# Performance work log

Hardware: AMD Instinct MI355X
Metric: run time of the kernel (lower is better)

The kernel has to match this reference:

```python
"""Two-layer hybrid decoder trunk (YOCO-style dual path).

Layer 0 (mixer A): DSA-style sparse attention. A lightweight token indexer scores every
causal key, each query keeps the top k = min(256, SEQ/4) keys, and attention runs over
the gathered keys only.
After layer 0 a single shared K/V (keys, values, MoBA block means) is produced from the
residual stream.
Layer 1 (mixer B): MoBA-style block-sparse attention over that shared K/V. Each query
keeps the top-3 fully-past blocks of 256 plus its own block, causal inside its own block.
Both mixers use QK-RMSNorm and a SiLU gate path of branch width. They share one
T5-style relative-position bias table.

Inputs : x (BATCH, SEQ, D_MODEL) float32 plus the parameters built in setup_inputs().
Output : (BATCH, SEQ, D_MODEL)
"""
import math
import jax, jax.numpy as jnp
from jax import lax
import numpy as np

D_MODEL = 1024
BATCH = 16
SEQ = 2048
DEPTH = 2

N_HEADS = 16
HEAD_DIM = D_MODEL // N_HEADS
N_KV_HEADS = 4
GROUP = N_HEADS // N_KV_HEADS
ATTN_WIDTH = N_HEADS * HEAD_DIM
KV_WIDTH = N_KV_HEADS * HEAD_DIM
IDX_HEADS = 8
IDX_DIM = 64
DSA_TOPK_MAX = 256
MOBA_BLOCK = 256
MOBA_TOPK = 3
REL_BUCKETS = 32
REL_MAX_DIST = 128
EPS = 1e-6
N_A_LAYERS = max(1, DEPTH // 2)
N_B_LAYERS = DEPTH - N_A_LAYERS
QBLK_A = 64
QBLK_B = 16
A_PARTS = [ATTN_WIDTH, KV_WIDTH, KV_WIDTH, ATTN_WIDTH, IDX_HEADS * IDX_DIM, IDX_HEADS, IDX_DIM]
A_COLS = sum(A_PARTS)
A_SPLITS = list(np.cumsum(A_PARTS)[:-1])


def rmsnorm(x, g):
    xf = x.astype(jnp.float32)
    y = xf * lax.rsqrt(jnp.mean(xf * xf, axis=-1, keepdims=True) + EPS)
    return (y * g.astype(jnp.float32)).astype(x.dtype)


def rel_bucket(dist):
    """T5 unidirectional bucket of causal distance t - s (int32)."""
    n = jnp.maximum(dist, 0)
    max_exact = REL_BUCKETS // 2
    nf = jnp.maximum(n, 1).astype(jnp.float32)
    large = max_exact + (jnp.log(nf / max_exact) / math.log(REL_MAX_DIST / max_exact)
                         * (REL_BUCKETS - max_exact)).astype(jnp.int32)
    large = jnp.minimum(large, REL_BUCKETS - 1)
    return jnp.where(n < max_exact, n, large)


def dsa_layer(x, norm_g, w_in, qn_g, kn_g, w_out, rel_bias):
    B, T, _ = x.shape
    h = rmsnorm(x, norm_g)
    q, k, v, gate, iq, iw, ik = jnp.split(h @ w_in, A_SPLITS, axis=-1)
    q = rmsnorm(q.reshape(B, T, N_KV_HEADS, GROUP, HEAD_DIM), qn_g)
    k = rmsnorm(k.reshape(B, T, N_KV_HEADS, HEAD_DIM), kn_g)
    v = v.reshape(B, T, N_KV_HEADS, HEAD_DIM)
    iq = iq.reshape(B, T, IDX_HEADS, IDX_DIM)
    iw = iw * IDX_HEADS ** -0.5
    topk = min(DSA_TOPK_MAX, T // 4)
    nblk = T // QBLK_A
    spos = jnp.arange(T)
    bidx = jnp.arange(B)[:, None, None]

    def block(i):
        t0 = i * QBLK_A
        qb = lax.dynamic_slice_in_dim(q, t0, QBLK_A, axis=1)
        iqb = lax.dynamic_slice_in_dim(iq, t0, QBLK_A, axis=1)
        iwb = lax.dynamic_slice_in_dim(iw, t0, QBLK_A, axis=1)
        tpos = t0 + jnp.arange(QBLK_A)
        causal = spos[None, :] <= tpos[:, None]
        isc = jnp.einsum('bqhd,bsd->bqhs', iqb, ik) * IDX_DIM ** -0.5
        iscore = jnp.einsum('bqh,bqhs->bqs', iwb, jax.nn.relu(isc)).astype(jnp.float32)
        iscore = jnp.where(causal[None], iscore, -jnp.inf)
        _, sel = lax.top_k(iscore, topk)
        valid = sel <= tpos[None, :, None]
        ks = k[bidx, sel]
        vs = v[bidx, sel]
        logits = jnp.einsum('bqgjd,bqkgd->bqgjk', qb, ks).astype(jnp.float32) * HEAD_DIM ** -0.5
        bias = rel_bias[rel_bucket(tpos[None, :, None] - sel)]
        bias = bias.reshape(B, QBLK_A, topk, N_KV_HEADS, GROUP).transpose(0, 1, 3, 4, 2)
        logits = jnp.where(valid[:, :, None, None, :], logits + bias.astype(jnp.float32), -jnp.inf)
        p = jax.nn.softmax(logits, axis=-1).astype(vs.dtype)
        o = jnp.einsum('bqgjk,bqkgd->bqgjd', p, vs)
        return o.reshape(B, QBLK_A, ATTN_WIDTH)

    o = lax.map(block, jnp.arange(nblk))
    o = o.transpose(1, 0, 2, 3).reshape(B, T, ATTN_WIDTH)
    return x + (o * jax.nn.silu(gate)) @ w_out


def shared_kv(x, norm_g, w_kv, kn_g):
    """Shared K/V for all mixer-B layers, as block-major keys/values and block means."""
    B, T, _ = x.shape
    h = rmsnorm(x, norm_g)
    k, v = jnp.split(h @ w_kv, 2, axis=-1)
    k = rmsnorm(k.reshape(B, T, N_KV_HEADS, HEAD_DIM), kn_g)
    v = v.reshape(B, T, N_KV_HEADS, HEAD_DIM)
    nb = -(-T // MOBA_BLOCK)
    pad = nb * MOBA_BLOCK - T
    kp = jnp.pad(k, ((0, 0), (0, pad), (0, 0), (0, 0)))
    vp = jnp.pad(v, ((0, 0), (0, pad), (0, 0), (0, 0)))
    kb = kp.reshape(B, nb, MOBA_BLOCK, N_KV_HEADS, HEAD_DIM).transpose(0, 3, 1, 2, 4)
    vb = vp.reshape(B, nb, MOBA_BLOCK, N_KV_HEADS, HEAD_DIM).transpose(0, 3, 1, 2, 4)
    counts = jnp.minimum(T - jnp.arange(nb) * MOBA_BLOCK, MOBA_BLOCK).astype(kb.dtype)
    kmean = kb.sum(axis=3) / counts[None, None, :, None]
    return kb, vb, kmean


def moba_layer(x, norm_g, w_in, qn_g, w_out, rel_bias, kb, vb, kmean):
    B, T, _ = x.shape
    h = rmsnorm(x, norm_g)
    q, gate = jnp.split(h @ w_in, 2, axis=-1)
    q = rmsnorm(q.reshape(B, T, N_KV_HEADS, GROUP, HEAD_DIM), qn_g)
    nb = kb.shape[2]
    nsel = min(MOBA_TOPK, nb - 1)
    bias_g = rel_bias.reshape(REL_BUCKETS, N_KV_HEADS, GROUP).transpose(1, 0, 2)
    r = jnp.arange(MOBA_BLOCK)
    bidx = jnp.arange(B)[:, None, None, None]
    gidx = jnp.arange(N_KV_HEADS)[None, None, :, None]
    nblk = T // QBLK_B

    def block(i):
        t0 = i * QBLK_B
        own = t0 // MOBA_BLOCK
        qb = lax.dynamic_slice_in_dim(q, t0, QBLK_B, axis=1)
        tpos = t0 + jnp.arange(QBLK_B)
        own_blk = jnp.full((B, QBLK_B, N_KV_HEADS, 1), own, dtype=jnp.int32)
        own_ok = jnp.ones((B, QBLK_B, N_KV_HEADS, 1), dtype=bool)
        if nsel > 0:
            gs = jnp.einsum('bqgjd,bgnd->bqgn', qb, kmean).astype(jnp.float32)
            gs = jnp.where(jnp.arange(nb) < own, gs, -jnp.inf)
            gv, sel = lax.top_k(gs, nsel)
            blocks = jnp.concatenate([sel.astype(jnp.int32), own_blk], axis=-1)
            ok = jnp.concatenate([jnp.isfinite(gv), own_ok], axis=-1)
        else:
            blocks, ok = own_blk, own_ok
        S = blocks.shape[-1]
        ks = kb[bidx, gidx, blocks]
        vs = vb[bidx, gidx, blocks]
        kpos = blocks[..., None] * MOBA_BLOCK + r
        mask = ok[..., None] & (kpos <= tpos[None, :, None, None, None])
        logits = jnp.einsum('bqgjd,bqgsrd->bqgjsr', qb, ks).astype(jnp.float32) * HEAD_DIM ** -0.5
        bucket = rel_bucket(tpos[None, :, None, None, None] - kpos)
        bias = bias_g[gidx[..., None], bucket]
        bias = jnp.moveaxis(bias, -1, 3).astype(jnp.float32)
        logits = jnp.where(mask[:, :, :, None], logits + bias, -jnp.inf)
        logits = logits.reshape(B, QBLK_B, N_KV_HEADS, GROUP, S * MOBA_BLOCK)
        p = jax.nn.softmax(logits, axis=-1).astype(vs.dtype)
        p = p.reshape(B, QBLK_B, N_KV_HEADS, GROUP, S, MOBA_BLOCK)
        o = jnp.einsum('bqgjsr,bqgsrd->bqgjd', p, vs)
        return o.reshape(B, QBLK_B, ATTN_WIDTH)

    o = lax.map(block, jnp.arange(nblk))
    o = o.transpose(1, 0, 2, 3).reshape(B, T, ATTN_WIDTH)
    return x + (o * jax.nn.silu(gate)) @ w_out


def setup_inputs(seed: int = 0) -> dict:
    key = jax.random.key(seed)
    ks = jax.random.split(key, 16)
    f32 = jnp.float32

    def nrm(k, shape, scale):
        return jax.random.normal(k, shape, f32) * scale

    def gain(k, shape):
        return 1.0 + 0.02 * jax.random.normal(k, shape, f32)

    return {
        "x": jax.random.normal(ks[0], (BATCH, SEQ, D_MODEL), f32),
        "norm_a_g": gain(ks[1], (N_A_LAYERS, D_MODEL)),
        "w_in_a": nrm(ks[2], (N_A_LAYERS, D_MODEL, A_COLS), D_MODEL ** -0.5),
        "qn_a_g": gain(ks[3], (N_A_LAYERS, HEAD_DIM)),
        "kn_a_g": gain(ks[4], (N_A_LAYERS, HEAD_DIM)),
        "w_out_a": nrm(ks[5], (N_A_LAYERS, ATTN_WIDTH, D_MODEL), ATTN_WIDTH ** -0.5),
        "rel_bias": nrm(ks[6], (REL_BUCKETS, N_HEADS), 0.5),
        "norm_kv_g": gain(ks[7], (D_MODEL,)),
        "w_kv": nrm(ks[8], (D_MODEL, 2 * KV_WIDTH), D_MODEL ** -0.5),
        "kn_b_g": gain(ks[9], (HEAD_DIM,)),
        "norm_b_g": gain(ks[10], (N_B_LAYERS, D_MODEL)),
        "w_in_b": nrm(ks[11], (N_B_LAYERS, D_MODEL, 2 * ATTN_WIDTH), D_MODEL ** -0.5),
        "qn_b_g": gain(ks[12], (N_B_LAYERS, HEAD_DIM)),
        "w_out_b": nrm(ks[13], (N_B_LAYERS, ATTN_WIDTH, D_MODEL), ATTN_WIDTH ** -0.5),
    }


def reference(x, norm_a_g, w_in_a, qn_a_g, kn_a_g, w_out_a, rel_bias, norm_kv_g, w_kv,
              kn_b_g, norm_b_g, w_in_b, qn_b_g, w_out_b):
    h = x
    kb = vb = kmean = None
    for layer in range(DEPTH):
        if layer < N_A_LAYERS:
            h = dsa_layer(h, norm_a_g[layer], w_in_a[layer], qn_a_g[layer], kn_a_g[layer],
                          w_out_a[layer], rel_bias)
            if layer == N_A_LAYERS - 1:
                kb, vb, kmean = shared_kv(h, norm_kv_g, w_kv, kn_b_g)
        else:
            j = layer - N_A_LAYERS
            h = moba_layer(h, norm_b_g[j], w_in_b[j], qn_b_g[j], w_out_b[j], rel_bias,
                           kb, vb, kmean)
    return h
```

## Files before the change

kernel.hip:

```cpp
#include <hip/hip_runtime.h>
#include <hip/hip_cooperative_groups.h>
#include <cstdio>
#include <cstdint>
__device__ __forceinline__ int lane_id_hw() { unsigned z = 0u; asm volatile("" : "+v"(z)); return (int)__builtin_amdgcn_mbcnt_hi(~0u, __builtin_amdgcn_mbcnt_lo(~0u, z)); }
namespace pg8 {
#define PG8_LAS __attribute__((address_space(3)))
typedef unsigned short bf16_t;
typedef short bf16x8 __attribute__((ext_vector_type(8)));
typedef float f32x4 __attribute__((ext_vector_type(4)));
typedef unsigned u32x4 __attribute__((ext_vector_type(4)));
constexpr int BM = 256, BK = 64, HALF = 128, HTB = HALF * BK * 2  , STAGE_BYTES = 8 * HTB, NXCD = 8, WGM = 8;

__host__ __device__ __forceinline__ int lds_byte(int r, int c) { const int st = (r >> 4) * 2 + (c >> 5), rr = r & 15, cc = c & 31, ob = rr * 64 + cc * 2; return st * 1024 + (ob ^ (((ob >> 9) & 1) << 5)); }
__host__ __device__ __forceinline__ void stage_rc(int b, int& R, int& C) { const int st = b / 1024, sb = b % 1024, swz = sb ^ (((sb >> 9) & 1) << 5); R = (st >> 1) * 16 + swz / 64; C = (st & 1) * 32 + (swz % 64) / 2; }
__host__ __device__ __forceinline__ int perm32(int rho) { const int n = rho >> 4, i = rho & 15; return 8 * (i >> 2) + 4 * n + (i & 3); }

struct Unit { int pm, pn; };
struct Gemm { const bf16_t* A; const bf16_t* Bt; int M, N, K; };

struct StaticOrder {
    int nM, nN, nwg, G, c;
    __host__ __device__ void init(int M, int N, int G_, int c_) { nM = M / BM; nN = N / BM; nwg = nM * nN; G = G_; c = c_; }
    __host__ __device__ bool next(int i, Unit& u) const {
        const long L = (long)i * G + c; if (L >= nwg) return false;
// ... 244 lines not shown
            const unsigned og = xb_add(&bar[XB_TOP], 1u);
            const unsigned tg = og / nx;
            if (og + 1u == (tg + 1u) * nx) xb_add(&bar[XB_TOPGEN], 1u);
            else XB_SPIN(xb_ld(&bar[XB_TOPGEN]) == tg, bar);
            }
            if (nx == 1u) (void)__hip_atomic_fetch_add(&bar[XB_XGEN(b.x)], 1u, __ATOMIC_RELAXED, __HIP_MEMORY_SCOPE_AGENT);
            __builtin_amdgcn_fence(__ATOMIC_ACQUIRE, "agent");
            if (nx > 1u) xb_add(&bar[XB_XGEN(b.x)], 1u);
            asm volatile("s_waitcnt vmcnt(0)" ::: "memory");
        } else {
            XB_SPIN(xb_ld(&bar[XB_XGEN(b.x)]) == gen, bar);
            __builtin_amdgcn_fence(__ATOMIC_ACQUIRE, "agent");
            asm volatile("s_waitcnt vmcnt(0)" ::: "memory");
        }
    }
    __syncthreads();
}

DI int slot_of(int gc) { const int u = gc & 255; return (gc & ~255) + 128 * ((u >> 5) & 1) + 32 * (u >> 6) + 16 * ((u >> 2) & 1) + 4 * ((u >> 3) & 3) + (u & 3); }

typedef pg8::f32x4 accq;
DI int pi32(int r) { return (r & ~12) | ((r & 4) << 1) | ((r & 8) >> 1); }
DI size_t kv_tile_elem(int row) { return (size_t)(row >> 5) * 16384; }
DI bf16* k_piece(bf16* KV, int row, int g, int bj, int fq) {
  return KV + kv_tile_elem(row) + (size_t)(((g * 4 + 2 * bj + (fq >> 1)) * 64 + (fq & 1) * 32 + pi32(row & 31)) * 8);
}
struct OrderR : pg8::StaticOrder {
  const float* rv; unsigned ldsb; int wv; mutable int k;
  DI void a_ready(const pg8::Unit& u) const {
    if (wv == 0) { const float* src = rv + (size_t)u.pm * 256 + lane_id_hw() * 4; unsigned keep; const unsigned dst = (unsigned)__builtin_amdgcn_readfirstlane((int)(ldsb + (unsigned)(k & 1) * 1024u));
      asm volatile("s_mov_b32 %0, m0\n\ts_mov_b32 m0, %2\n\ts_nop 0\n\tglobal_load_lds_dwordx4 %1, off\n\ts_mov_b32 m0, %0\n\ts_nop 0" : "=&s"(keep) : "v"(src), "s"(dst) : "memory"); }
    ++k;
  }
};
struct OrderS : pg8::StaticOrder {
  const float* sv; unsigned ldsb; int wv; mutable int k;
  DI void a_ready(const pg8::Unit& u) const {
    if (wv == 0) { const char* src = (const char*)(sv + (size_t)u.pm * 1024) + lane_id_hw() * 16; const unsigned dst0 = ldsb + (unsigned)(k & 1) * 4096u;
#pragma unroll
      for (int i = 0; i < 4; ++i) { unsigned keep; const unsigned d_ = (unsigned)__builtin_amdgcn_readfirstlane((int)(dst0 + (unsigned)i * 1024u)); const char* p_ = src + i * 1024;
        asm volatile("s_mov_b32 %0, m0\n\ts_mov_b32 m0, %2\n\ts_nop 0\n\tglobal_load_lds_dwordx4 %1, off\n\ts_mov_b32 m0, %0\n\ts_nop 0" : "=&s"(keep) : "v"(p_), "s"(d_) : "memory"); } }
    ++k;
  }
};
DI void load_gain(float (&gv)[2][2][4], const float* g, int fq, float sc) {
#pragma unroll
// ... 34 lines not shown
  static constexpr bool PERM = false, AFTER_DRAIN = false;
  bf16 *Q, *KV, *SG, *IQ, *IK; float* IW; const float *qn_g, *kn_g; const LAS float* rl; mutable int k;
  DI void operator()(const accq (&acc)[2][2][4][2], const pg8::Unit& u, int wr, int wc, int fr, int fq) const {
    const int pn = u.pn, row0 = u.pm * 256 + wr * 64 + fr; const LAS float* rinv = rl + (k & 1) * 256 - u.pm * 256; ++k;
    if (pn <= 4) {
      float gv[2][2][4]; load_gain(gv, pn < 4 ? qn_g : kn_g, fq, pn < 4 ? C2 : 1.0f);
#pragma unroll
      for (int ai = 0; ai < 2; ++ai)
#pragma unroll
        for (int m = 0; m < 4; ++m) { const int row = row0 + 128 * ai + 16 * m; const float ri = rinv[row];
          float v[2][2][4]; float ss = 0.f;
#pragma unroll
          for (int bj = 0; bj < 2; ++bj)
#pragma unroll
            for (int n = 0; n < 2; ++n)
#pragma unroll
              for (int e = 0; e < 4; ++e) { v[bj][n][e] = acc[ai][bj][m][n][e] * ri; ss += v[bj][n][e] * v[bj][n][e]; }
          ss += __shfl_xor(ss, 16); ss += __shfl_xor(ss, 32);
          const float rn = rsqrtf(ss * (1.0f / 64.0f) + EPS);
#pragma unroll
          for (int bj = 0; bj < 2; ++bj) {
            u32x4 w; w.x = cvtpk(v[bj][0][0] * rn * gv[bj][0][0], v[bj][0][1] * rn * gv[bj][0][1]); w.y = cvtpk(v[bj][0][2] * rn * gv[bj][0][2], v[bj][0][3] * rn * gv[bj][0][3]);
            w.z = cvtpk(v[bj][1][0] * rn * gv[bj][1][0], v[bj][1][1] * rn * gv[bj][1][1]); w.w = cvtpk(v[bj][1][2] * rn * gv[bj][1][2], v[bj][1][3] * rn * gv[bj][1][3]);
            bf16* dst = pn < 4 ? Q + (size_t)row * 1024 + (4 * pn + wc) * 64 + 8 * fq + 32 * bj : k_piece(KV, row, wc, bj, fq);
            *(u32x4*)dst = w; } }
    } else if (pn == 5) {
#pragma unroll
      for (int ai = 0; ai < 2; ++ai)
#pragma unroll
        for (int m = 0; m < 4; ++m) { const int row = row0 + 128 * ai + 16 * m; v_store_scaled(acc, ai, m, KV, row, wc, fq, rinv[row]); }
    } else if (pn <= 9) {
#pragma unroll
      for (int ai = 0; ai < 2; ++ai)
#pragma unroll
        for (int m = 0; m < 4; ++m) { const int row = row0 + 128 * ai + 16 * m; plain_store<1>(acc, ai, m, rinv[row], SG + (size_t)row * 1024 + 256 * (pn - 6) + 64 * wc + 8 * fq); }
    } else if (pn <= 11) {
#pragma unroll
      for (int ai = 0; ai < 2; ++ai)
#pragma unroll
        for (int m = 0; m < 4; ++m) { const int row = row0 + 128 * ai + 16 * m; plain_store<0>(acc, ai, m, 0.125f * rinv[row], IQ + (size_t)row * 512 + 256 * (pn - 10) + 64 * wc + 8 * fq); }
    } else {
      if (wc == 0) {
#pragma unroll
        for (int ai = 0; ai < 2; ++ai)
#pragma unroll
          for (int m = 0; m < 4; ++m) { const int row = row0 + 128 * ai + 16 * m; const float sc = rinv[row];
#pragma unroll
// ... 25 lines not shown
        for (int n = 0; n < 2; ++n)
#pragma unroll
          for (int e = 0; e < 4; ++e) cs[bj][n][e] = 0.f;
#pragma unroll
      for (int ai = 0; ai < 2; ++ai)
#pragma unroll
        for (int m = 0; m < 4; ++m) { const int row = row0 + 128 * ai + 16 * m; const float ri = RINV2(row);
          float v[2][2][4]; float ss = 0.f;
#pragma unroll
          for (int bj = 0; bj < 2; ++bj)
#pragma unroll
            for (int n = 0; n < 2; ++n)
#pragma unroll
              for (int e = 0; e < 4; ++e) { v[bj][n][e] = acc[ai][bj][m][n][e] * ri; ss += v[bj][n][e] * v[bj][n][e]; }
          ss += __shfl_xor(ss, 16); ss += __shfl_xor(ss, 32);
          const float rn = rsqrtf(ss * (1.0f / 64.0f) + EPS);
#pragma unroll
          for (int bj = 0; bj < 2; ++bj) {
#pragma unroll
            for (int n = 0; n < 2; ++n)
#pragma unroll
              for (int e = 0; e < 4; ++e) { v[bj][n][e] = v[bj][n][e] * rn * gv[bj][n][e]; cs[bj][n][e] += v[bj][n][e]; }
            u32x4 w; w.x = cvtpk(v[bj][0][0], v[bj][0][1]); w.y = cvtpk(v[bj][0][2], v[bj][0][3]); w.z = cvtpk(v[bj][1][0], v[bj][1][1]); w.w = cvtpk(v[bj][1][2], v[bj][1][3]);
            bf16* dst = pn != 0 ? Q + (size_t)row * 1024 + (4 * (pn - 2) + wc) * 64 + 8 * fq + 32 * bj : k_piece(KV, row, wc, bj, fq);
            *(u32x4*)dst = w; } }
      if (pn == 0) {
        float* km = KM + ((size_t)((u.pm >> 3) * 4 + wc) * 8 + (u.pm & 7)) * 64 + 8 * fq;
#pragma unroll
        for (int bj = 0; bj < 2; ++bj)
#pragma unroll
          for (int n = 0; n < 2; ++n)
#pragma unroll
            for (int e = 0; e < 4; ++e) { float t = cs[bj][n][e]; t += __shfl_xor(t, 1); t += __shfl_xor(t, 2); t += __shfl_xor(t, 4); t += __shfl_xor(t, 8);
              if (fr == 0) atomicAdd(km + 32 * bj + 4 * n + e, t * (1.0f / 256.0f)); }
      }
    } else if (pn == 1) {
#pragma unroll
      for (int ai = 0; ai < 2; ++ai)
#pragma unroll
        for (int m = 0; m < 4; ++m) { const int row = row0 + 128 * ai + 16 * m; const float ri = RINV2(row);
          v_store_scaled(acc, ai, m, KV, row, wc, fq, ri); }
    } else {
#pragma unroll
      for (int ai = 0; ai < 2; ++ai)
#pragma unroll
        for (int m = 0; m < 4; ++m) { const int row = row0 + 128 * ai + 16 * m; plain_store<1>(acc, ai, m, RINV2(row), SG + (size_t)row * 1024 + 256 * (pn - 6) + 64 * wc + 8 * fq); }
    }
  }
};
DI void unpack8(const u32x4 w, float (&f)[8]) { f[0] = bflo(w.x); f[1] = bfhi(w.x); f[2] = bflo(w.y); f[3] = bfhi(w.y); f[4] = bflo(w.z); f[5] = bfhi(w.z); f[6] = bflo(w.w); f[7] = bfhi(w.w); }
struct EpiRes {
  static constexpr bool PERM = false, AFTER_DRAIN = false;
  const bf16* res; float* out; LAS unsigned char* stg0;
  DI void operator()(const accq (&acc)[2][2][4][2], const pg8::Unit& u, int wr, int wc, int fr, int fq) const {
    const int row0 = u.pm * 256 + wr * 64 + fr, col0 = u.pn * 256 + 64 * wc + 8 * fq; LAS unsigned char* stg = stg0 + (wr * 4 + wc) * 2304; const int lane = fq * 16 + fr, r8 = lane >> 3, p8 = lane & 7;
#pragma unroll
    for (int ai = 0; ai < 2; ++ai)
#pragma unroll
      for (int m = 0; m < 4; ++m) { const size_t off = (size_t)(row0 + 128 * ai + 16 * m) * 1024 + col0;
#pragma unroll
        for (int bj = 0; bj < 2; ++bj) { float f[8]; unpack8(*(const u32x4*)(res + off + 32 * bj), f);
          f32x4 o0 = acc[ai][bj][m][0], o1 = acc[ai][bj][m][1];
          o0.x += f[0]; o0.y += f[1]; o0.z += f[2]; o0.w += f[3]; o1.x += f[4]; o1.y += f[5]; o1.z += f[6]; o1.w += f[7];
          *(LAS f32x4*)(stg + fr * 144 + fq * 32) = o0; *(LAS f32x4*)(stg + fr * 144 + fq * 32 + 16) = o1;
          asm volatile("" ::: "memory");
          const f32x4 a = *(const LAS f32x4*)(stg + r8 * 144 + p8 * 16), b = *(const LAS f32x4*)(stg + (r8 + 8) * 144 + p8 * 16);
          float* ob = out + (size_t)(row0 - fr + 128 * ai + 16 * m) * 1024 + u.pn * 256 + 64 * wc + 32 * bj + 4 * p8;
          __builtin_nontemporal_store(a, (f32x4*)(ob + (size_t)r8 * 1024)); __builtin_nontemporal_store(b, (f32x4*)(ob + (size_t)(r8 + 8) * 1024));
          asm volatile("" ::: "memory"); } }
  }
};
struct EpiRes2 {
  static constexpr bool PERM = false, AFTER_DRAIN = false;
  bf16* xh; float* ssq4; LAS float* part;
  DI void operator()(const accq (&acc)[2][2][4][2], const pg8::Unit& u, int wr, int wc, int fr, int fq) const {
    const int row0 = u.pm * 256 + wr * 64 + fr, col0 = u.pn * 256 + 64 * wc + 8 * fq;
#pragma unroll
    for (int ai = 0; ai < 2; ++ai)
#pragma unroll
      for (int m = 0; m < 4; ++m) { const int row = row0 + 128 * ai + 16 * m; const size_t off = (size_t)row * 1024 + col0; float ss = 0.f;
#pragma unroll
        for (int bj = 0; bj < 2; ++bj) { float f[8]; unpack8(*(const u32x4*)(xh + off + 32 * bj), f);
#pragma unroll
          for (int n = 0; n < 2; ++n)
#pragma unroll
            for (int e = 0; e < 4; ++e) { f[4 * n + e] += acc[ai][bj][m][n][e]; ss += f[4 * n + e] * f[4 * n + e]; }
          u32x4 w; w.x = cvtpk(f[0], f[1]); w.y = cvtpk(f[2], f[3]); w.z = cvtpk(f[4], f[5]); w.w = cvtpk(f[6], f[7]);
          *(u32x4*)(xh + off + 32 * bj) = w; }
        ss += __shfl_xor(ss, 16); ss += __shfl_xor(ss, 32);
        if (fq == 0) part[wc * 256 + (row - u.pm * 256)] = ss; }
    asm volatile("s_waitcnt lgkmcnt(0)" ::: "memory"); __builtin_amdgcn_s_barrier();
    const int t = (wr * 4 + wc) * 64 + fq * 16 + fr;
    if (t < 256) ssq4[(size_t)(u.pm * 256 + t) * 4 + u.pn] = (part[t] + part[256 + t]) + (part[512 + t] + part[768 + t]);
  }
};
DI int srccol_A(int gc) { if (gc < 3072) return gc; if (gc < 3136) return 3080 + (gc - 3072); if (gc < 3144) return 3072 + (gc - 3136); return -1; }
DI void trans_item(const float* W, int Ns, const float* gk, bf16* Wt, int item, int nblk, int kindA, LAS float* scr, int lane) {
  const int kb = item / nblk, nb = item % nblk, k0 = 64 * kb, gc0 = 32 * nb;
  const int n = lane & 31, gc = gc0 + n; const int sc = kindA ? srccol_A(gc) : gc;
  const int c = lane & 7;
  float v[32];
  const float* wp = W + (size_t)(k0 + (lane >> 5)) * Ns + (sc >= 0 ? sc : 0);
#pragma unroll
  for (int i = 0; i < 32; ++i) v[i] = __builtin_nontemporal_load(wp + (size_t)(2 * i) * Ns);
  f32x4 g0 = {1.f, 1.f, 1.f, 1.f}, g1 = {1.f, 1.f, 1.f, 1.f};
// ... 79 lines not shown
    const float lt = l[j] + __shfl_xor(l[j], 32); const float inv = 1.0f / lt;
#pragma unroll
    for (int dt = 0; dt < 2; ++dt)
#pragma unroll
      for (int a = 0; a < 4; ++a) {
        f32x4 v; v.x = O[j][dt][4 * a + 0] * inv; v.y = O[j][dt][4 * a + 1] * inv; v.z = O[j][dt][4 * a + 2] * inv; v.w = O[j][dt][4 * a + 3] * inv;
        *(LAS f32x4*)(wb + (wt ^ ((8 * dt + 2 * a) << 4))) = v;
      }
    asm volatile("" ::: "memory");
#pragma unroll
    for (int i = 0; i < 4; ++i) {
      const int x0 = rt ^ ((i & 1) << 7);
      const f32x4 a0 = *(const LAS f32x4*)(rb + i * 2048 + x0), a1 = *(const LAS f32x4*)(rb + i * 2048 + (x0 ^ 16));
      const u32x4 g = sg[j][i]; u32x4 w;
      w.x = cvtpk(a0.x * bflo(g.x), a0.y * bfhi(g.x)); w.y = cvtpk(a0.z * bflo(g.y), a0.w * bfhi(g.y));
      w.z = cvtpk(a1.x * bflo(g.z), a1.y * bfhi(g.z)); w.w = cvtpk(a1.z * bflo(g.w), a1.w * bfhi(g.w));
      *(u32x4*)(OG + goff + (size_t)i * 8192 + j * 64) = w;
    }
    asm volatile("" ::: "memory");
  }
}
DI void build_btab(LAS unsigned char* lds, const float* rel_bias, int tid_) {
  LAS float* bt = (LAS float*)(lds + L_BTAB);
  for (int i = tid_; i < 16 * 192; i += 512) { const int h = i / 192, dist = i % 192 - 31;
    bt[i] = dist < 0 ? -INFINITY : (dist < 128 ? (rel_bias[(int)BKT[dist] * 16 + h] - rel_bias[31 * 16 + h]) * LOG2E : 0.f); }
}
DI unsigned causal16(int q, int hi) { unsigned m = 0;
#pragma unroll
  for (int r = 0; r < 16; ++r) m |= (kidx(r, hi) <= q) ? (1u << r) : 0u;
  return m; }

DI void dsa_unit(LAS unsigned char* lds, const Ptrs& P, int b, int qt, int wave_) {
  int tid = wave_ * 64 + lane_id_hw(); asm volatile("" : "+v"(tid));
  const int lane = tid & 63, w = __builtin_amdgcn_readfirstlane(tid >> 6), q = lane & 31, hi = lane >> 5;
  const int t0 = 32 * qt, nkt = qt + 1; const size_t rowb = (size_t)b * SEQ;
  LAS unsigned short* maskl = (LAS unsigned short*)(lds + L_MASK);
  bf16x8 qf[2][4];
#pragma unroll
  for (int j = 0; j < 2; ++j)
#pragma unroll
    for (int s = 0; s < 4; ++s) qf[j][s] = *(const bf16x8*)(P.Q + (rowb + t0 + q) * 1024 + (2 * w + j) * 64 + 16 * s + 8 * hi);
  __syncthreads();
  if (qt >= 8) {
    const bf16* ikb = P.IK + (size_t)(b * 64) * 2048 + lane * 8;
    bf16x8 ikc[4], ikn[4];
#pragma unroll
    for (int s = 0; s < 4; ++s) ikc[s] = *(const bf16x8*)(ikb + (size_t)w * 2048 + 512 * s);
    LAS float* wl = (LAS float*)(lds + L_HIST);
    { f32x4 wv = {0.f, 0.f, 0.f, 0.f}; if (tid < 64) wv = *(const f32x4*)(P.IW + (rowb + t0) * 8 + tid * 4);
      const int row = tid >> 4, ch = tid & 15; const u32x4* src = (const u32x4*)(P.IQ + (rowb + t0 + row) * 512);
#pragma unroll
      for (int c = 0; c < 4; ++c) *(LAS u32x4*)(lds + L_IQ + row * IQ_STRIDE + (ch + 16 * c) * 16) = __builtin_nontemporal_load(src + ch + 16 * c);
      if (tid < 64) *(LAS f32x4*)(wl + tid * 4) = wv; }
    __syncthreads();
    unsigned pl[4][16];
#pragma unroll
    for (int B = 0; B < 4; ++B) {
#pragma unroll
      for (int h2 = 0; h2 < 2; ++h2) {
        const int kt = w + 8 * (2 * B + h2);
        if (2 * B + h2 < 7) { const int ktn = (kt + 8 < nkt) ? kt + 8 : w;
#pragma unroll
          for (int s = 0; s < 4; ++s) ikn[s] = *(const bf16x8*)(ikb + (size_t)ktn * 2048 + 512 * s); }
        float sc[16];
        if (2 * B + h2 == 0 || kt < nkt) {
#pragma unroll
          for (int s = 0; s < 4; ++s) asm volatile("" : "+v"(ikc[s]));
#pragma unroll
          for (int r = 0; r < 16; ++r) sc[r] = 0.f;
#pragma unroll 2
          for (int hd = 0; hd < 8; ++hd) {
            f32x16 c;
#pragma unroll
            for (int r = 0; r < 16; ++r) c[r] = 0.f;
#pragma unroll
            for (int s = 0; s < 4; ++s) { const bf16x8 bq = *(const LAS bf16x8*)(lds + L_IQ + q * IQ_STRIDE + (hd * 64 + 16 * s + 8 * hi) * 2); c = MFMA32(ikc[s], bq, c); }
            const float wh = wl[q * 8 + hd];
#pragma unroll
            for (int r = 0; r < 16; ++r) { const int ci_ = __builtin_bit_cast(int, (float)c[r]); sc[r] += wh * __builtin_bit_cast(float, ci_ > 0 ? ci_ : 0); asm("" : "+v"(sc[r])); }
          }
          if (kt == qt) {
#pragma unroll
            for (int r = 0; r < 16; ++r) if (kidx(r, hi) > q) sc[r] = -INFINITY;
          }
        } else {
#pragma unroll
          for (int r = 0; r < 16; ++r) sc[r] = -INFINITY;
        }
#pragma unroll
        for (int v = 0; v < 16; ++v) {
          if (h2 == 0) pl[B][v] = __builtin_bit_cast(unsigned, __builtin_amdgcn_cvt_pkrtz(sc[v], 0.f));
          else pl[B][v] |= __builtin_bit_cast(unsigned, __builtin_amdgcn_cvt_pkrtz(0.f, sc[v]));
        }
#pragma unroll
        for (int s = 0; s < 4; ++s) ikc[s] = ikn[s];
      }
#pragma unroll
      for (int v = 0; v < 16; ++v) { const unsigned u = pl[B][v]; pl[B][v] = u ^ (((u >> 15) & 0x00010001u) * 0x7FFFu); }
#define TR_STAGE(J, MJ) _Pragma("unroll") for (int k = 0; k < 16; ++k) if ((k & (J)) == 0) { const unsigned t = ((pl[B][k] >> (J)) ^ pl[B][k + (J)]) & (MJ); pl[B][k + (J)] ^= t; pl[B][k] ^= t << (J); }
      TR_STAGE(8, 0x00FF00FFu) TR_STAGE(4, 0x0F0F0F0Fu) TR_STAGE(2, 0x33333333u) TR_STAGE(1, 0x55555555u)
#undef TR_STAGE
      pl[B][15] = ~pl[B][15];
#pragma unroll
      for (int v = 0; v < 16; ++v) asm volatile("" : "+v"(pl[B][v]));
      __builtin_amdgcn_sched_barrier(0);
    }
    LAS unsigned* cb = (LAS unsigned*)(lds + L_HIST + 32 * 257 * 4);
    if (tid < 64) cb[tid] = 0u;
    __syncthreads();
    unsigned mm[4] = {0xFFFFFFFFu, 0xFFFFFFFFu, 0xFFFFFFFFu, 0xFFFFFFFFu}, gt[4] = {0u, 0u, 0u, 0u}, Gtot = 0u, prev0 = 0u, prev1 = 0u;
#pragma unroll
    for (int bit = 15; bit >= 0; --bit) {
      unsigned t4[4]; unsigned cnt = 0u;
#pragma unroll
      for (int B = 0; B < 4; ++B) { t4[B] = mm[B] & pl[B][bit]; cnt += (unsigned)__builtin_popcount(t4[B]); }
      LAS unsigned* cw = cb + ((bit & 1) ? 32 : 0) + q;
      __hip_atomic_fetch_add(cw, cnt, __ATOMIC_RELAXED, __HIP_MEMORY_SCOPE_WORKGROUP);
      __syncthreads();
      const unsigned run = *cw; unsigned tot;
      if (bit & 1) { tot = run - prev1; prev1 = run; } else { tot = run - prev0; prev0 = run; }
      const bool acc1 = (Gtot + tot) >= 256u;
#pragma unroll
      for (int B = 0; B < 4; ++B) { if (acc1) mm[B] = t4[B]; else { gt[B] |= t4[B]; mm[B] ^= t4[B]; } }
      if (!acc1) Gtot += tot;
    }
    LAS unsigned short* tm = (LAS unsigned short*)(lds + L_HIST + 1024); LAS unsigned short* pf = (LAS unsigned short*)(lds + L_HIST + 1024 + 8192);
#pragma unroll
    for (int B = 0; B < 4; ++B) {
      tm[((w + 8 * (2 * B)) * 32 + q) * 2 + hi] = (unsigned short)(mm[B] & 0xFFFFu);
      tm[((w + 8 * (2 * B + 1)) * 32 + q) * 2 + hi] = (unsigned short)(mm[B] >> 16);
    }
    __syncthreads();
#pragma unroll
    for (int e = 0; e < 4; ++e) {
      const int qq = 4 * w + e;
      const unsigned c = (unsigned)__builtin_popcount(((const LAS unsigned*)tm)[lane * 32 + qq]);
      unsigned incl = c;
#pragma unroll
      for (int o = 1; o < 64; o <<= 1) { const unsigned t = __shfl_up(incl, o); if (lane >= o) incl += t; }
      pf[lane * 32 + qq] = (unsigned short)(incl - c);
    }
    __syncthreads();
    { const unsigned need = 256u - Gtot;
#pragma unroll
      for (int B = 0; B < 4; ++B) {
        unsigned sel = gt[B];
#pragma unroll
        for (int h2 = 0; h2 < 2; ++h2) {
          const unsigned t16 = (mm[B] >> (16 * h2)) & 0xFFFFu;
          if (t16) {
            const int kt = w + 8 * (2 * B + h2);
            const unsigned pair = ((const LAS unsigned*)tm)[kt * 32 + q], base = pf[kt * 32 + q];
            const unsigned c0 = (unsigned)__builtin_popcount(pair & 0xFFu), c1 = (unsigned)__builtin_popcount(pair & 0xFF0000u), c2 = (unsigned)__builtin_popcount(pair & 0xFF00u);
            const unsigned offL = base + (hi ? c0 : 0u), offH = base + (hi ? c0 + c1 + c2 : c0 + c1);
            unsigned rem = t16;
            while (rem) { const int pos = __builtin_ctz(rem); rem &= rem - 1u;
              const unsigned below = (unsigned)__builtin_popcount(t16 & ((1u << pos) - 1u) & (pos >= 8 ? 0xFF00u : 0xFFu));
              if ((pos >= 8 ? offH : offL) + below < need) sel |= 1u << (pos + 16 * h2); }
          }
        }
        if (w + 8 * (2 * B) < nkt) maskl[(w + 8 * (2 * B)) * 64 + lane] = (unsigned short)(sel & 0xFFFFu);
        if (w + 8 * (2 * B + 1) < nkt) maskl[(w + 8 * (2 * B + 1)) * 64 + lane] = (unsigned short)(sel >> 16);
      } }
// ... 35 lines not shown
    kv_wait(vB);
    if (kt + 1 >= nkt) break;
    k_dma(TSRC(kt + 3), voff, kring + 4096u); v_load(vA, TSRC(kt + 2) + 16384, voff);
    if (qt - (kt + 1) <= 4) add_bias(cB, bt0, (t0 + q) - (32 * (kt + 1) + 8 * hi));
    { const unsigned m16 = maskl[(kt + 1) * 64 + lane];
      qk_tile(cA, kl, qf); sm_pv<0>(O, l, cB, vB, m16); }
    kv_wait(vA);
    if (kt + 2 >= nkt) break;
  }
#undef TSRC
  { int tid2 = lane_id_hw(); asm volatile("" : "+v"(tid2)); const int lane2 = tid2 & 63;
    attn_store(O, l, P.SG, P.OG, rowb + t0, 2 * w, ringp, lane2); }
}

DI void moba_unit(LAS unsigned char* lds, const Ptrs& P, int b, int qt, int wave_) {
  int tid = wave_ * 64 + lane_id_hw(); asm volatile("" : "+v"(tid));
  const int lane = tid & 63, w = __builtin_amdgcn_readfirstlane(tid >> 6), q = lane & 31, hi = lane >> 5;
  const int t0 = 32 * qt, ob = qt >> 3; const size_t rowb = (size_t)b * SEQ;
  LAS unsigned char* selm = lds + L_SELM; LAS unsigned* blkw = (LAS unsigned*)(lds + L_BLK);
  bf16x8 qf[2][4];
#pragma unroll
  for (int j = 0; j < 2; ++j)
#pragma unroll
    for (int s = 0; s < 4; ++s) qf[j][s] = *(const bf16x8*)(P.Q + (rowb + t0 + q) * 1024 + (2 * w + j) * 64 + 16 * s + 8 * hi);
  __syncthreads();
  if (tid == 0) blkw[0] = 0u;
  __syncthreads();
  if (ob > 0) {
    const int qq = tid & 31, gg = (tid >> 5) & 3, part = tid >> 7;
    float gs[7];
#pragma unroll
    for (int n = 0; n < 7; ++n) gs[n] = 0.f;
    const bf16* qp = P.Q + (rowb + t0 + qq) * 1024 + gg * 256 + part * 16;
#pragma unroll
    for (int c = 0; c < 2; ++c) {
      float qs[8];
#pragma unroll
      for (int e = 0; e < 8; ++e) qs[e] = 0.f;
#pragma unroll
      for (int j = 0; j < 4; ++j) { const u32x4 v = *(const u32x4*)(qp + j * 64 + c * 8);
        qs[0] += bflo(v.x); qs[1] += bfhi(v.x); qs[2] += bflo(v.y); qs[3] += bfhi(v.y); qs[4] += bflo(v.z); qs[5] += bfhi(v.z); qs[6] += bflo(v.w); qs[7] += bfhi(v.w); }
#pragma unroll
      for (int n = 0; n < 7; ++n) if (n < ob) { const f32x4* km = (const f32x4*)(P.KM + ((size_t)(b * 4 + gg) * 8 + n) * 64 + part * 16 + c * 8); const f32x4 k0 = km[0], k1 = km[1];
        gs[n] += (qs[0] * k0.x + qs[1] * k0.y + qs[2] * k0.z + qs[3] * k0.w) + (qs[4] * k1.x + qs[5] * k1.y + qs[6] * k1.z + qs[7] * k1.w); }
    }
    LAS float* gp = (LAS float*)lds + (size_t)(part * 128 + gg * 32 + qq) * 8;
#pragma unroll
    for (int n = 0; n < 7; ++n) gp[n] = gs[n];
  }
  __syncthreads();
  if (tid < 128) {
    const int qq = tid & 31, gg = tid >> 5; unsigned sel = 0;
    if (ob > 0) {
      float gs[7]; const LAS float* gp = (const LAS float*)lds + (size_t)(gg * 32 + qq) * 8;
#pragma unroll
      for (int n = 0; n < 7; ++n) gs[n] = (n < ob) ? ((gp[n] + gp[1024 + n]) + (gp[2048 + n] + gp[3072 + n])) : -INFINITY;
#pragma unroll
      for (int n = 0; n < 7; ++n) { if (n < ob) { int rank = 0;
#pragma unroll
          for (int m = 0; m < 7; ++m) if (m != n && m < ob) rank += ((gs[m] > gs[n]) || (gs[m] == gs[n] && m < n)) ? 1 : 0;
          if (rank < 3) sel |= 1u << n; } }
    }
    selm[gg * 32 + qq] = (unsigned char)sel;
    if (sel) __hip_atomic_fetch_or(blkw, sel, __ATOMIC_RELAXED, __HIP_MEMORY_SCOPE_WORKGROUP);
  }
  __syncthreads();
  const int g = w >> 1;
  const unsigned mysel = selm[g * 32 + q];
  const unsigned blk = (unsigned)__builtin_amdgcn_readfirstlane(blkw[0]) | (1u << ob);
  const bf16* img = P.KV + (size_t)(b * 64) * 16384;
  const unsigned lds0 = (unsigned)(uintptr_t)lds;
#pragma unroll
  for (int j = 0; j < 2; ++j)
#pragma unroll
    for (int s = 0; s < 4; ++s) asm volatile("" : "+v"(qf[j][s]));
  f32x16 O[2][2]; float l[2] = {0.f, 0.f};
#pragma unroll
  for (int j = 0; j < 2; ++j)
#pragma unroll
    for (int dt = 0; dt < 2; ++dt)
#pragma unroll
      for (int r = 0; r < 16; ++r) O[j][dt][r] = 0.f;
  const LAS float* bt0 = (const LAS float*)(lds + L_BTAB) + (2 * w) * 192;
#define NEXT_TILE(kt_, out_) do { int kn_ = (kt_) + 1; if (kn_ > qt) kn_ = -1; else if (((blk >> (kn_ >> 3)) & 1u) == 0u) kn_ = 8 * ((kn_ >> 3) + __builtin_ctz(blk >> (kn_ >> 3))); (out_) = kn_; } while (0)
  LAS unsigned char* ringp = lds + 65536 + w * 8192;
  const char* ksrc = (const char*)img + g * 4096; const unsigned voff = (unsigned)lane * 16u;
  const unsigned kring = lds0 + (unsigned)w * 8192u; const LAS unsigned char* kl = lds + w * 8192 + lane * 16;
  int ta = 8 * __builtin_ctz(blk), tb, tc, td;
  NEXT_TILE(ta, tb); tc = -1; if (tb >= 0) NEXT_TILE(tb, tc);
  const int tfirst = ta;
// ... 194 lines not shown
```

Measured before the change: 952.0 us.

## Tile Q layout, MFMA block gating, batch epilogue loads, ballot prefix scan

```diff
diff --git a/kernel.hip b/kernel.hip
--- a/kernel.hip
+++ b/kernel.hip
@@ -290,6 +290,9 @@
 typedef pg8::f32x4 accq;
 DI int pi32(int r) { return (r & ~12) | ((r & 4) << 1) | ((r & 8) >> 1); }
 DI size_t kv_tile_elem(int row) { return (size_t)(row >> 5) * 16384; }
+DI bf16* q_piece(bf16* Q, int row, int head, int bj, int fq) {
+  return Q + ((size_t)(row >> 5) * 16 + head) * 2048 + (size_t)(((2 * bj + (fq >> 1)) * 64 + (fq & 1) * 32 + (row & 31)) * 8);
+}
 DI bf16* k_piece(bf16* KV, int row, int g, int bj, int fq) {
   return KV + kv_tile_elem(row) + (size_t)(((g * 4 + 2 * bj + (fq >> 1)) * 64 + (fq & 1) * 32 + pi32(row & 31)) * 8);
 }
@@ -370,7 +373,7 @@
           for (int bj = 0; bj < 2; ++bj) {
             u32x4 w; w.x = cvtpk(v[bj][0][0] * rn * gv[bj][0][0], v[bj][0][1] * rn * gv[bj][0][1]); w.y = cvtpk(v[bj][0][2] * rn * gv[bj][0][2], v[bj][0][3] * rn * gv[bj][0][3]);
             w.z = cvtpk(v[bj][1][0] * rn * gv[bj][1][0], v[bj][1][1] * rn * gv[bj][1][1]); w.w = cvtpk(v[bj][1][2] * rn * gv[bj][1][2], v[bj][1][3] * rn * gv[bj][1][3]);
-            bf16* dst = pn < 4 ? Q + (size_t)row * 1024 + (4 * pn + wc) * 64 + 8 * fq + 32 * bj : k_piece(KV, row, wc, bj, fq);
+            bf16* dst = pn < 4 ? q_piece(Q, row, 4 * pn + wc, bj, fq) : k_piece(KV, row, wc, bj, fq);
             *(u32x4*)dst = w; } }
     } else if (pn == 5) {
 #pragma unroll
@@ -442,17 +445,26 @@
 #pragma unroll
               for (int e = 0; e < 4; ++e) { v[bj][n][e] = v[bj][n][e] * rn * gv[bj][n][e]; cs[bj][n][e] += v[bj][n][e]; }
             u32x4 w; w.x = cvtpk(v[bj][0][0], v[bj][0][1]); w.y = cvtpk(v[bj][0][2], v[bj][0][3]); w.z = cvtpk(v[bj][1][0], v[bj][1][1]); w.w = cvtpk(v[bj][1][2], v[bj][1][3]);
-            bf16* dst = pn != 0 ? Q + (size_t)row * 1024 + (4 * (pn - 2) + wc) * 64 + 8 * fq + 32 * bj : k_piece(KV, row, wc, bj, fq);
+            bf16* dst = pn != 0 ? q_piece(Q, row, 4 * (pn - 2) + wc, bj, fq) : k_piece(KV, row, wc, bj, fq);
             *(u32x4*)dst = w; } }
       if (pn == 0) {
-        float* km = KM + ((size_t)((u.pm >> 3) * 4 + wc) * 8 + (u.pm & 7)) * 64 + 8 * fq;
+        LAS float* kp = (LAS float*)rl + 2048 + wc * 64 + 8 * fq;
+        float tt[2][2][4];
 #pragma unroll
         for (int bj = 0; bj < 2; ++bj)
 #pragma unroll
           for (int n = 0; n < 2; ++n)
 #pragma unroll
-            for (int e = 0; e < 4; ++e) { float t = cs[bj][n][e]; t += __shfl_xor(t, 1); t += __shfl_xor(t, 2); t += __shfl_xor(t, 4); t += __shfl_xor(t, 8);
-              if (fr == 0) atomicAdd(km + 32 * bj + 4 * n + e, t * (1.0f / 256.0f)); }
+            for (int e = 0; e < 4; ++e) { float t = cs[bj][n][e]; t += __shfl_xor(t, 1); t += __shfl_xor(t, 2); t += __shfl_xor(t, 4); t += __shfl_xor(t, 8); tt[bj][n][e] = t;
+              if (fr == 0 && wr == 1) kp[32 * bj + 4 * n + e] = t; }
+        asm volatile("s_waitcnt lgkmcnt(0)" ::: "memory"); __builtin_amdgcn_s_barrier();
+        if (fr == 0 && wr == 0) { float* km = KM + ((size_t)((u.pm >> 3) * 4 + wc) * 8 + (u.pm & 7)) * 64 + 8 * fq;
+#pragma unroll
+          for (int bj = 0; bj < 2; ++bj)
+#pragma unroll
+            for (int n = 0; n < 2; ++n)
+#pragma unroll
+              for (int e = 0; e < 4; ++e) km[32 * bj + 4 * n + e] = (tt[bj][n][e] + kp[32 * bj + 4 * n + e]) * (1.0f / 256.0f); }
       }
     } else if (pn == 1) {
 #pragma unroll
@@ -474,12 +486,19 @@
   const bf16* res; float* out; LAS unsigned char* stg0;
   DI void operator()(const accq (&acc)[2][2][4][2], const pg8::Unit& u, int wr, int wc, int fr, int fq) const {
     const int row0 = u.pm * 256 + wr * 64 + fr, col0 = u.pn * 256 + 64 * wc + 8 * fq; LAS unsigned char* stg = stg0 + (wr * 4 + wc) * 2304; const int lane = fq * 16 + fr, r8 = lane >> 3, p8 = lane & 7;
+    u32x4 rv[2][4][2];
 #pragma unroll
     for (int ai = 0; ai < 2; ++ai)
 #pragma unroll
-      for (int m = 0; m < 4; ++m) { const size_t off = (size_t)(row0 + 128 * ai + 16 * m) * 1024 + col0;
-#pragma unroll
-        for (int bj = 0; bj < 2; ++bj) { float f[8]; unpack8(*(const u32x4*)(res + off + 32 * bj), f);
+      for (int m = 0; m < 4; ++m)
+#pragma unroll
+        for (int bj = 0; bj < 2; ++bj) rv[ai][m][bj] = *(const u32x4*)(res + (size_t)(row0 + 128 * ai + 16 * m) * 1024 + col0 + 32 * bj);
+#pragma unroll
+    for (int ai = 0; ai < 2; ++ai)
+#pragma unroll
+      for (int m = 0; m < 4; ++m) {
+#pragma unroll
+        for (int bj = 0; bj < 2; ++bj) { float f[8]; unpack8(rv[ai][m][bj], f);
           f32x4 o0 = acc[ai][bj][m][0], o1 = acc[ai][bj][m][1];
           o0.x += f[0]; o0.y += f[1]; o0.z += f[2]; o0.w += f[3]; o1.x += f[4]; o1.y += f[5]; o1.z += f[6]; o1.w += f[7];
           *(LAS f32x4*)(stg + fr * 144 + fq * 32) = o0; *(LAS f32x4*)(stg + fr * 144 + fq * 32 + 16) = o1;
@@ -495,12 +514,19 @@
   bf16* xh; float* ssq4; LAS float* part;
   DI void operator()(const accq (&acc)[2][2][4][2], const pg8::Unit& u, int wr, int wc, int fr, int fq) const {
     const int row0 = u.pm * 256 + wr * 64 + fr, col0 = u.pn * 256 + 64 * wc + 8 * fq;
+    u32x4 xv[2][4][2];
 #pragma unroll
     for (int ai = 0; ai < 2; ++ai)
 #pragma unroll
+      for (int m = 0; m < 4; ++m)
+#pragma unroll
+        for (int bj = 0; bj < 2; ++bj) xv[ai][m][bj] = *(const u32x4*)(xh + (size_t)(row0 + 128 * ai + 16 * m) * 1024 + col0 + 32 * bj);
+#pragma unroll
+    for (int ai = 0; ai < 2; ++ai)
+#pragma unroll
       for (int m = 0; m < 4; ++m) { const int row = row0 + 128 * ai + 16 * m; const size_t off = (size_t)row * 1024 + col0; float ss = 0.f;
 #pragma unroll
-        for (int bj = 0; bj < 2; ++bj) { float f[8]; unpack8(*(const u32x4*)(xh + off + 32 * bj), f);
+        for (int bj = 0; bj < 2; ++bj) { float f[8]; unpack8(xv[ai][m][bj], f);
 #pragma unroll
           for (int n = 0; n < 2; ++n)
 #pragma unroll
@@ -626,8 +652,13 @@
 }
 DI void build_btab(LAS unsigned char* lds, const float* rel_bias, int tid_) {
   LAS float* bt = (LAS float*)(lds + L_BTAB);
-  for (int i = tid_; i < 16 * 192; i += 512) { const int h = i / 192, dist = i % 192 - 31;
-    bt[i] = dist < 0 ? -INFINITY : (dist < 128 ? (rel_bias[(int)BKT[dist] * 16 + h] - rel_bias[31 * 16 + h]) * LOG2E : 0.f); }
+  int bk[6]; float vb[6], vf[6];
+#pragma unroll
+  for (int k = 0; k < 6; ++k) { const int i = tid_ + 512 * k, dist = i % 192 - 31; bk[k] = (int)BKT[dist < 0 ? 0 : (dist > 127 ? 127 : dist)]; }
+#pragma unroll
+  for (int k = 0; k < 6; ++k) { const int i = tid_ + 512 * k, h = i / 192; vb[k] = rel_bias[bk[k] * 16 + h]; vf[k] = rel_bias[31 * 16 + h]; }
+#pragma unroll
+  for (int k = 0; k < 6; ++k) { const int i = tid_ + 512 * k, dist = i % 192 - 31; bt[i] = dist < 0 ? -INFINITY : (dist < 128 ? (vb[k] - vf[k]) * LOG2E : 0.f); }
 }
 DI unsigned causal16(int q, int hi) { unsigned m = 0;
 #pragma unroll
@@ -643,7 +674,7 @@
 #pragma unroll
   for (int j = 0; j < 2; ++j)
 #pragma unroll
-    for (int s = 0; s < 4; ++s) qf[j][s] = *(const bf16x8*)(P.Q + (rowb + t0 + q) * 1024 + (2 * w + j) * 64 + 16 * s + 8 * hi);
+    for (int s = 0; s < 4; ++s) qf[j][s] = *(const bf16x8*)(P.Q + ((size_t)(b * 64 + qt) * 16 + (2 * w + j)) * 2048 + s * 512 + lane * 8);
   __syncthreads();
   if (qt >= 8) {
     const bf16* ikb = P.IK + (size_t)(b * 64) * 2048 + lane * 8;
@@ -660,6 +691,7 @@
     unsigned pl[4][16];
 #pragma unroll
     for (int B = 0; B < 4; ++B) {
+      if (B == 0 || w + 16 * B < nkt) {
 #pragma unroll
       for (int h2 = 0; h2 < 2; ++h2) {
         const int kt = w + 8 * (2 * B + h2);
@@ -700,11 +732,15 @@
         for (int s = 0; s < 4; ++s) ikc[s] = ikn[s];
       }
 #pragma unroll
-      for (int v = 0; v < 16; ++v) { const unsigned u = pl[B][v]; pl[B][v] = u ^ (((u >> 15) & 0x00010001u) * 0x7FFFu); }
+      for (int v = 0; v < 16; ++v) { const unsigned u = pl[B][v]; const s16x2 sg = __builtin_bit_cast(s16x2, u) >> (s16x2){15, 15}; pl[B][v] = u ^ (__builtin_bit_cast(unsigned, sg) & 0x7FFF7FFFu); }
 #define TR_STAGE(J, MJ) _Pragma("unroll") for (int k = 0; k < 16; ++k) if ((k & (J)) == 0) { const unsigned t = ((pl[B][k] >> (J)) ^ pl[B][k + (J)]) & (MJ); pl[B][k + (J)] ^= t; pl[B][k] ^= t << (J); }
       TR_STAGE(8, 0x00FF00FFu) TR_STAGE(4, 0x0F0F0F0Fu) TR_STAGE(2, 0x33333333u) TR_STAGE(1, 0x55555555u)
 #undef TR_STAGE
       pl[B][15] = ~pl[B][15];
+      } else {
+#pragma unroll
+        for (int v = 0; v < 16; ++v) pl[B][v] = v < 10 ? 0xFFFFFFFFu : 0u;
+      }
 #pragma unroll
       for (int v = 0; v < 16; ++v) asm volatile("" : "+v"(pl[B][v]));
       __builtin_amdgcn_sched_barrier(0);
@@ -739,10 +775,13 @@
     for (int e = 0; e < 4; ++e) {
       const int qq = 4 * w + e;
       const unsigned c = (unsigned)__builtin_popcount(((const LAS unsigned*)tm)[lane * 32 + qq]);
-      unsigned incl = c;
-#pragma unroll
-      for (int o = 1; o < 64; o <<= 1) { const unsigned t = __shfl_up(incl, o); if (lane >= o) incl += t; }
-      pf[lane * 32 + qq] = (unsigned short)(incl - c);
+      unsigned excl = 0u;
+#pragma unroll
+      for (int k = 0; k < 6; ++k) {
+        const unsigned long long bm = __builtin_amdgcn_ballot_w64(((c >> k) & 1u) != 0u);
+        excl += __builtin_amdgcn_mbcnt_hi((unsigned)(bm >> 32), __builtin_amdgcn_mbcnt_lo((unsigned)bm, 0u)) << k;
+      }
+      pf[lane * 32 + qq] = (unsigned short)excl;
     }
     __syncthreads();
     { const unsigned need = 256u - Gtot;
@@ -824,50 +863,47 @@
 #pragma unroll
   for (int j = 0; j < 2; ++j)
 #pragma unroll
-    for (int s = 0; s < 4; ++s) qf[j][s] = *(const bf16x8*)(P.Q + (rowb + t0 + q) * 1024 + (2 * w + j) * 64 + 16 * s + 8 * hi);
+    for (int s = 0; s < 4; ++s) qf[j][s] = *(const bf16x8*)(P.Q + ((size_t)(b * 64 + qt) * 16 + (2 * w + j)) * 2048 + s * 512 + lane * 8);
+  const int g = w >> 1;
+  bf16x8 akh[4], akl[4];
+  { const int ia = lane & 31, kh = lane >> 5, nb_ = ia < 4 ? ia : ia - 4; const bool av = (ia < 4 || (ia >= 8 && ia < 11)) && nb_ < ob;
+    const float* kmp = P.KM + ((size_t)(b * 4 + g) * 8 + (av ? nb_ : 0)) * 64 + 8 * kh;
+#pragma unroll
+    for (int s = 0; s < 4; ++s) { const f32x4 k0 = *(const f32x4*)(kmp + 16 * s), k1 = *(const f32x4*)(kmp + 16 * s + 4);
+      u32x4 hw; hw.x = cvtpk(k0.x, k0.y); hw.y = cvtpk(k0.z, k0.w); hw.z = cvtpk(k1.x, k1.y); hw.w = cvtpk(k1.z, k1.w);
+      u32x4 lw; lw.x = cvtpk(k0.x - bflo(hw.x), k0.y - bfhi(hw.x)); lw.y = cvtpk(k0.z - bflo(hw.y), k0.w - bfhi(hw.y)); lw.z = cvtpk(k1.x - bflo(hw.z), k1.y - bfhi(hw.z)); lw.w = cvtpk(k1.z - bflo(hw.w), k1.w - bfhi(hw.w));
+      if (!av) { hw = (u32x4){0u, 0u, 0u, 0u}; lw = hw; }
+      akh[s] = __builtin_bit_cast(bf16x8, hw); akl[s] = __builtin_bit_cast(bf16x8, lw); } }
   __syncthreads();
   if (tid == 0) blkw[0] = 0u;
+  f32x16 cs;
+#pragma unroll
+  for (int r = 0; r < 16; ++r) cs[r] = 0.f;
+#pragma unroll
+  for (int j = 0; j < 2; ++j)
+#pragma unroll
+    for (int s = 0; s < 4; ++s) { cs = MFMA32(akh[s], qf[j][s], cs); cs = MFMA32(akl[s], qf[j][s], cs); }
+  LAS float* gpx = (LAS float*)lds + (size_t)(g * 32 + q) * 8;
+  if ((w & 1) && hi == 0) {
+#pragma unroll
+    for (int n = 0; n < 7; ++n) gpx[n] = cs[n]; }
   __syncthreads();
-  if (ob > 0) {
-    const int qq = tid & 31, gg = (tid >> 5) & 3, part = tid >> 7;
-    float gs[7];
-#pragma unroll
-    for (int n = 0; n < 7; ++n) gs[n] = 0.f;
-    const bf16* qp = P.Q + (rowb + t0 + qq) * 1024 + gg * 256 + part * 16;
-#pragma unroll
-    for (int c = 0; c < 2; ++c) {
-      float qs[8];
-#pragma unroll
-      for (int e = 0; e < 8; ++e) qs[e] = 0.f;
-#pragma unroll
-      for (int j = 0; j < 4; ++j) { const u32x4 v = *(const u32x4*)(qp + j * 64 + c * 8);
-        qs[0] += bflo(v.x); qs[1] += bfhi(v.x); qs[2] += bflo(v.y); qs[3] += bfhi(v.y); qs[4] += bflo(v.z); qs[5] += bfhi(v.z); qs[6] += bflo(v.w); qs[7] += bfhi(v.w); }
-#pragma unroll
-      for (int n = 0; n < 7; ++n) if (n < ob) { const f32x4* km = (const f32x4*)(P.KM + ((size_t)(b * 4 + gg) * 8 + n) * 64 + part * 16 + c * 8); const f32x4 k0 = km[0], k1 = km[1];
-        gs[n] += (qs[0] * k0.x + qs[1] * k0.y + qs[2] * k0.z + qs[3] * k0.w) + (qs[4] * k1.x + qs[5] * k1.y + qs[6] * k1.z + qs[7] * k1.w); }
-    }
-    LAS float* gp = (LAS float*)lds + (size_t)(part * 128 + gg * 32 + qq) * 8;
-#pragma unroll
-    for (int n = 0; n < 7; ++n) gp[n] = gs[n];
-  }
-  __syncthreads();
-  if (tid < 128) {
-    const int qq = tid & 31, gg = tid >> 5; unsigned sel = 0;
+  if (!(w & 1) && hi == 0) {
+    unsigned sel = 0;
     if (ob > 0) {
-      float gs[7]; const LAS float* gp = (const LAS float*)lds + (size_t)(gg * 32 + qq) * 8;
-#pragma unroll
-      for (int n = 0; n < 7; ++n) gs[n] = (n < ob) ? ((gp[n] + gp[1024 + n]) + (gp[2048 + n] + gp[3072 + n])) : -INFINITY;
+      float gs[7];
+#pragma unroll
+      for (int n = 0; n < 7; ++n) gs[n] = (n < ob) ? (cs[n] + gpx[n]) : -INFINITY;
 #pragma unroll
       for (int n = 0; n < 7; ++n) { if (n < ob) { int rank = 0;
 #pragma unroll
           for (int m = 0; m < 7; ++m) if (m != n && m < ob) rank += ((gs[m] > gs[n]) || (gs[m] == gs[n] && m < n)) ? 1 : 0;
           if (rank < 3) sel |= 1u << n; } }
     }
-    selm[gg * 32 + qq] = (unsigned char)sel;
+    selm[g * 32 + q] = (unsigned char)sel;
     if (sel) __hip_atomic_fetch_or(blkw, sel, __ATOMIC_RELAXED, __HIP_MEMORY_SCOPE_WORKGROUP);
   }
   __syncthreads();
-  const int g = w >> 1;
   const unsigned mysel = selm[g * 32 + q];
   const unsigned blk = (unsigned)__builtin_amdgcn_readfirstlane(blkw[0]) | (1u << ob);
   const bf16* img = P.KV + (size_t)(b * 64) * 16384;
```

After: 918.8 us. 3.5% less time.
